# Performance work log

Measured on AMD Instinct MI355X. Metric: run time of the kernel, lower is better.

The kernel has to match this reference:

```python
"""Two-layer hybrid decoder trunk (parallel gated token mixers, Griffin-style merge).

Per layer i (pre-RMSNorm, plain residual adds):
  h = RMSNorm(x)
  z = h @ W_in                       single combined input projection whose columns are split into
       [conformer GLU value | conformer GLU gate | shortconv B | shortconv C | shortconv V |
        merge gate A | merge gate B]
  branch A (Conformer conv module): GLU -> causal depthwise conv (width 31) -> LayerNorm over
       channels -> swish -> pointwise projection to D_MODEL
  branch B (LFM2-style short conv): B * causal_dwconv_w3(C * V) -> projection to D_MODEL
  merge: sigmoid(gA) * yA + sigmoid(gB) * yB, then one output projection W_o, residual add
  channel mixer: RMSNorm -> up-projection to (gate, value) -> causal depthwise conv (width 3) on
       the gate path -> GELU(gate) * value -> down-projection, residual add
  per-layer embedding: x += sigmoid(RMSNorm(x) @ W_pg) * (p[i] @ W_p)
Final RMSNorm.

Inputs: x (BATCH, SEQ, D_MODEL) f32, p (DEPTH, BATCH, SEQ, PLE_DIM) f32, stacked per-layer weights.
Output: (BATCH, SEQ, D_MODEL).
"""
import jax, jax.numpy as jnp
from jax import lax

D_MODEL = 1024
BATCH = 2
SEQ = 8192
DEPTH = 2

PLE_DIM = 256
D_CONF = D_MODEL // 2
D_SC = D_MODEL // 2
CONF_KERNEL = 31
SC_KERNEL = 3
FFN_KERNEL = 3
D_FF = 2816
EPS = 1e-6

W_IN_COLS = 2 * D_CONF + 3 * D_SC + 2 * D_MODEL


def rmsnorm(x, g):
    xf = x.astype(jnp.float32)
    y = xf * lax.rsqrt(jnp.mean(xf * xf, axis=-1, keepdims=True) + EPS)
    return (y * g.astype(jnp.float32)).astype(x.dtype)


def layernorm(x, g, b):
    xf = x.astype(jnp.float32)
    mu = jnp.mean(xf, axis=-1, keepdims=True)
    var = jnp.mean(jnp.square(xf - mu), axis=-1, keepdims=True)
    y = (xf - mu) * lax.rsqrt(var + EPS)
    return (y * g.astype(jnp.float32) + b.astype(jnp.float32)).astype(x.dtype)


def causal_dwconv(u, w):
    """Causal depthwise conv over positions. u: (B, S, C), w: (K, C); w[K-1] hits position t."""
    k, c = w.shape
    return lax.conv_general_dilated(
        u, w[:, None, :].astype(u.dtype),
        window_strides=(1,), padding=[(k - 1, 0)],
        dimension_numbers=("NWC", "WIO", "NWC"),
        feature_group_count=c)


def setup_inputs(seed: int = 0) -> dict:
    key = jax.random.key(seed)
    ks = jax.random.split(key, 24)
    f32 = jnp.float32

    def dense(k, shape, fan_in):
        return jax.random.normal(k, shape, f32) * (fan_in ** -0.5)

    def gain(k, shape):
        return 1.0 + 0.05 * jax.random.normal(k, shape, f32)

    def small(k, shape):
        return 0.02 * jax.random.normal(k, shape, f32)

    L = DEPTH
    return {
        "x": jax.random.normal(ks[0], (BATCH, SEQ, D_MODEL), f32),
        "p": jax.random.normal(ks[1], (DEPTH, BATCH, SEQ, PLE_DIM), f32),
        "g_mix": gain(ks[2], (L, D_MODEL)),
        "w_in": dense(ks[3], (L, D_MODEL, W_IN_COLS), D_MODEL),
        "b_gate": small(ks[4], (L, 2 * D_MODEL)),
        "conv_a_w": dense(ks[5], (L, CONF_KERNEL, D_CONF), CONF_KERNEL),
        "conv_a_b": small(ks[6], (L, D_CONF)),
        "ln_a_g": gain(ks[7], (L, D_CONF)),
        "ln_a_b": small(ks[8], (L, D_CONF)),
        "w_a_out": dense(ks[9], (L, D_CONF, D_MODEL), D_CONF),
        "conv_b_w": dense(ks[10], (L, SC_KERNEL, D_SC), SC_KERNEL),
        "w_b_out": dense(ks[11], (L, D_SC, D_MODEL), D_SC),
        "w_o": dense(ks[12], (L, D_MODEL, D_MODEL), D_MODEL),
        "g_ffn": gain(ks[13], (L, D_MODEL)),
        "w_up": dense(ks[14], (L, D_MODEL, 2 * D_FF), D_MODEL),
        "conv_f_w": dense(ks[15], (L, FFN_KERNEL, D_FF), FFN_KERNEL),
        "conv_f_b": small(ks[16], (L, D_FF)),
        "w_down": dense(ks[17], (L, D_FF, D_MODEL), D_FF),
        "g_ple": gain(ks[18], (L, D_MODEL)),
        "w_ple": dense(ks[19], (L, PLE_DIM, D_MODEL), PLE_DIM),
        "w_ple_gate": dense(ks[20], (L, D_MODEL, D_MODEL), D_MODEL),
        "g_final": gain(ks[21], (D_MODEL,)),
    }


def reference(x, p, g_mix, w_in, b_gate, conv_a_w, conv_a_b, ln_a_g, ln_a_b, w_a_out,
              conv_b_w, w_b_out, w_o, g_ffn, w_up, conv_f_w, conv_f_b, w_down,
              g_ple, w_ple, w_ple_gate, g_final):
    o1 = D_CONF
    o2 = o1 + D_CONF
    o3 = o2 + D_SC
    o4 = o3 + D_SC
    o5 = o4 + D_SC
    o6 = o5 + D_MODEL
    for i in range(DEPTH):
        h = rmsnorm(x, g_mix[i])
        z = jnp.einsum("bsd,dn->bsn", h, w_in[i])
        a_val, a_gt = z[..., :o1], z[..., o1:o2]
        sc_b, sc_c, sc_v = z[..., o2:o3], z[..., o3:o4], z[..., o4:o5]
        gate_logits = z[..., o5:] + b_gate[i]
        g_a = jax.nn.sigmoid(gate_logits[..., :D_MODEL])
        g_b = jax.nn.sigmoid(gate_logits[..., D_MODEL:])

        a = a_val * jax.nn.sigmoid(a_gt)
        a = causal_dwconv(a, conv_a_w[i]) + conv_a_b[i]
        a = jax.nn.silu(layernorm(a, ln_a_g[i], ln_a_b[i]))
        y_a = jnp.einsum("bsc,cd->bsd", a, w_a_out[i])

        s = sc_b * causal_dwconv(sc_c * sc_v, conv_b_w[i])
        y_b = jnp.einsum("bsc,cd->bsd", s, w_b_out[i])

        x = x + jnp.einsum("bsd,de->bse", g_a * y_a + g_b * y_b, w_o[i])

        h = rmsnorm(x, g_ffn[i])
        u = jnp.einsum("bsd,df->bsf", h, w_up[i])
        f_gate = causal_dwconv(u[..., :D_FF], conv_f_w[i]) + conv_f_b[i]
        f = jax.nn.gelu(f_gate, approximate=True) * u[..., D_FF:]
        x = x + jnp.einsum("bsf,fd->bsd", f, w_down[i])

        pg = jax.nn.sigmoid(jnp.einsum("bsd,de->bse", rmsnorm(x, g_ple[i]), w_ple_gate[i]))
        x = x + pg * jnp.einsum("bsk,kd->bsd", p[i], w_ple[i])

    return rmsnorm(x, g_final)
```

## Files before the change

### kernel.hip

```cpp
#ifndef EMU
#include <hip/hip_runtime.h>
#include <cstdio>
#include <cstdint>
#define HD __host__ __device__ __forceinline__
#else
#include <cstdio>
#include <cstdint>
#include <cmath>
#include <cstring>
#define HD inline
#endif

#ifndef SEQ_LEN
#define SEQ_LEN 8192
#endif
constexpr int BATCH = 2, SEQ = SEQ_LEN, D = 1024, M = BATCH * SEQ;
constexpr int DC = 512, DSC = 512, NIN = 4608, DFF = 2816, NUP = 2 * DFF, PLE = 256, CKA = 31, NLAYER = 2;
constexpr float EPS = 1e-6f;
constexpr int NQ_UP = (M + 61) / 62;
constexpr int NT_UP = (NQ_UP + 3) / 4;

typedef unsigned short bf16_t;
typedef short bf16x8 __attribute__((ext_vector_type(8)));
typedef float f32x4 __attribute__((ext_vector_type(4)));
// ... 8 lines not shown
#if defined(__HIP_DEVICE_COMPILE__)
    unsigned r; asm volatile("v_cvt_pk_bf16_f32 %0, %1, %2" : "=v"(r) : "v"(lo), "v"(hi)); return r;
#else
    return f2bf(lo) | (f2bf(hi) << 16);
#endif
}
HD float bf_lo(unsigned w) { return bits2f(w << 16); }
HD float bf_hi(unsigned w) { return bits2f(w & 0xffff0000u); }
HD float fexp2(float x) {
#if defined(__HIP_DEVICE_COMPILE__)
    return __builtin_amdgcn_exp2f(x);
#else
    return exp2f(x);
#endif
}
HD float frcp(float x) {
#if defined(__HIP_DEVICE_COMPILE__)
    return __builtin_amdgcn_rcpf(x);
#else
    return 1.0f / x;
#endif
}
HD float frsq(float x) {
#if defined(__HIP_DEVICE_COMPILE__)
    return __builtin_amdgcn_rsqf(x);
#else
    return 1.0f / sqrtf(x);
#endif
}
HD float sigm(float x) { return frcp(1.0f + fexp2(-1.44269504089f * x)); }
HD float gelu_tanh(float x) { const float y = x * (1.5957691216f + 0.0713548163f * x * x); return x * sigm(y); }
HD f32x4 sigm4(f32x4 v) { return (f32x4){sigm(v[0]), sigm(v[1]), sigm(v[2]), sigm(v[3])}; }
HD u32x4 pk8(f32x4 a, f32x4 b) { u32x4 w; w.x = pk2(a[0], a[1]); w.y = pk2(a[2], a[3]); w.z = pk2(b[0], b[1]); w.w = pk2(b[2], b[3]); return w; }
HD u32x2 pk4(f32x4 a) { u32x2 w; w.x = pk2(a[0], a[1]); w.y = pk2(a[2], a[3]); return w; }
HD f32x4 unpk_lo(u32x4 w) { return (f32x4){bf_lo(w.x), bf_hi(w.x), bf_lo(w.y), bf_hi(w.y)}; }
HD f32x4 unpk_hi(u32x4 w) { return (f32x4){bf_lo(w.z), bf_hi(w.z), bf_lo(w.w), bf_hi(w.w)}; }
HD f32x4 unpk4(u32x2 w) { return (f32x4){bf_lo(w.x), bf_hi(w.x), bf_lo(w.y), bf_hi(w.y)}; }
#if defined(__HIP_DEVICE_COMPILE__)
#define CFENCE() asm volatile("" ::: "memory")
#define LAUNDER(x) asm volatile("" : "+v"(x))
#else
#define CFENCE() do {} while (0)
#define LAUNDER(x) do {} while (0)
#endif
HD float hsum4(f32x4 a) { return (a[0] + a[1]) + (a[2] + a[3]); }

HD float row_rs(const float* SS, int g) {
    const f32x4* p = (const f32x4*)(SS + (size_t)g * 16);
    const f32x4 a = p[0], b = p[1], c = p[2], d = p[3];
    const float s = (hsum4(a) + hsum4(b)) + (hsum4(c) + hsum4(d));
    return frsq(s * (1.0f / (float)D) + EPS);
}

template <class Sh> HD float row_rs_q(const float* SS, int g, int fq, int lane, const Sh& sh) {
    float s = hsum4(*(const f32x4*)(SS + (size_t)g * 16 + fq * 4));
    s += sh(s, lane ^ 16); s += sh(s, lane ^ 32);
    return frsq(s * (1.0f / (float)D) + EPS);
}

HD int win_dst(int s) {
    if (s < 512) return 256 * (s >> 7) + (s & 127);
    if (s < 1024) { const int c = s - 512; return 256 * (c >> 7) + 128 + (c & 127); }
    if (s < 1536) return 2048 + (s - 1024);
    if (s < 2048) { const int c = s - 1536; return 256 * (4 + (c >> 7)) + (c & 127); }
    if (s < 2560) { const int c = s - 2048; return 256 * (4 + (c >> 7)) + 128 + (c & 127); }
    if (s < 3584) { const int c = s - 2560; return 256 * (10 + (c >> 7)) + (c & 127); }
    { const int c = s - 3584; return 256 * (10 + (c >> 7)) + 128 + (c & 127); }
}
HD int wup_dst(int s) { if (s < DFF) return 256 * (s >> 7) + (s & 127); const int c = s - DFF; return 256 * (c >> 7) + 128 + (c & 127); }

constexpr int BM = 256, BK = 64, HALF = 128, HTB = HALF * BK * 2  , STAGE_BYTES = 8 * HTB, NXCD = 8, WGM = 8;
struct Unit { int pm, pn; };
struct Gemm { const bf16_t* A; const bf16_t* Bt; int K; };
struct StaticOrder {
    int nM, nN, nwg, G, c;
    HD void init(int nM_, int nN_, int G_, int c_) { nM = nM_; nN = nN_; nwg = nM * nN; G = G_; c = c_; }
    HD bool next(int i, Unit& u) const {
        const long L = (long)i * G + c; if (L >= nwg) return false;
        int wgid = (int)L; { const int q = nwg / NXCD, r = nwg % NXCD, xcd = wgid % NXCD, off = wgid / NXCD; wgid = (xcd < r ? xcd * (q + 1) : r * (q + 1) + (xcd - r) * q) + off; }
        const int nig = WGM * nN, gid = wgid / nig, fm = gid * WGM, gsz = (nM - fm) < WGM ? (nM - fm) : WGM;
        u.pm = fm + ((wgid % nig) % gsz); u.pn = (wgid % nig) / gsz; return true;
    }
    HD void a_ready(const Unit&) const {}
    HD void done(const Unit&) const {}
};

typedef f32x4 Acc[2][2][4][2];

struct EpiE {
    static constexpr bool PERM = true, AFTER_DRAIN = false, HAS_MID = false; static constexpr int MID_T = -1;
    bf16_t* E;
    template <class Sh> HD void operator()(const Acc& acc, const Unit& u, int wr, int wc, int fr, int fq, const Sh&) const {
        const int cb = u.pn * 256 + wc * 32 + 8 * fq;
#pragma unroll
        for (int ai = 0; ai < 2; ++ai)
#pragma unroll
            for (int m = 0; m < 4; ++m) { const int g = u.pm * 256 + ai * 128 + wr * 64 + m * 16 + fr; bf16_t* rowp = E + (size_t)g * D + cb;
#pragma unroll
                for (int bj = 0; bj < 2; ++bj) *(u32x4*)(rowp + bj * 128) = pk8(acc[ai][bj][m][0], acc[ai][bj][m][1]); }
    }
    template <class Sh> HD void mid(Acc&, const Unit&, int, int, int, int, const Sh&) const {}
};

struct EpiIn {
    static constexpr bool PERM = true, AFTER_DRAIN = false, HAS_MID = false; static constexpr int MID_T = -1;
    const float* SS; const float* bgate; bf16_t *AGLU, *CV, *BS, *GR, *GB;
    template <class Sh> HD void operator()(const Acc& acc, const Unit& u, int wr, int wc, int fr, int fq, const Sh& sh) const {
        const int cb = wc * 32 + 8 * fq;
        const int pn = u.pn, grow = u.pm * 256 + wr * 64 + fr, lane = fq * 16 + fr;
        float rsv[2][4];
#pragma unroll
        for (int ai = 0; ai < 2; ++ai)
#pragma unroll
            for (int m = 0; m < 4; ++m) rsv[ai][m] = row_rs_q(SS, grow + ai * 128 + m * 16, fq, lane, sh);
        if (pn < 4) {
#pragma unroll
            for (int ai = 0; ai < 2; ++ai)
#pragma unroll
                for (int m = 0; m < 4; ++m) { const int g = grow + ai * 128 + m * 16; const float rs = rsv[ai][m];
                    *(u32x4*)(AGLU + (size_t)g * DC + pn * 128 + cb) = pk8((acc[ai][0][m][0] * rs) * sigm4(acc[ai][1][m][0] * rs), (acc[ai][0][m][1] * rs) * sigm4(acc[ai][1][m][1] * rs)); }
        } else if (pn < 8) {
#pragma unroll
            for (int ai = 0; ai < 2; ++ai)
#pragma unroll
                for (int m = 0; m < 4; ++m) { const int g = grow + ai * 128 + m * 16; const float r2 = rsv[ai][m] * rsv[ai][m];
                    *(u32x4*)(CV + (size_t)g * DSC + (pn - 4) * 128 + cb) = pk8(acc[ai][0][m][0] * acc[ai][1][m][0] * r2, acc[ai][0][m][1] * acc[ai][1][m][1] * r2); }
        } else if (pn < 10) {
#pragma unroll
            for (int ai = 0; ai < 2; ++ai)
#pragma unroll
                for (int m = 0; m < 4; ++m) { const int g = grow + ai * 128 + m * 16; const float rs = rsv[ai][m];
                    bf16_t* rowp = BS + (size_t)g * DSC + (pn - 8) * 256 + cb;
                    *(u32x4*)rowp = pk8(acc[ai][0][m][0] * rs, acc[ai][0][m][1] * rs); *(u32x4*)(rowp + 128) = pk8(acc[ai][1][m][0] * rs, acc[ai][1][m][1] * rs); }
        } else {
            const int t = pn - 10; const float* pa = bgate + t * 128 + cb; const float* pb = bgate + D + t * 128 + cb;
            const f32x4 ba0 = *(const f32x4*)pa, ba1 = *(const f32x4*)(pa + 4), bb0 = *(const f32x4*)pb, bb1 = *(const f32x4*)(pb + 4);
#pragma unroll
            for (int ai = 0; ai < 2; ++ai)
#pragma unroll
                for (int m = 0; m < 4; ++m) { const int g = grow + ai * 128 + m * 16; const float rs = rsv[ai][m];
                    const size_t o = (size_t)g * D + t * 128 + cb;
                    const f32x4 la0 = acc[ai][0][m][0] * rs + ba0, la1 = acc[ai][0][m][1] * rs + ba1, lb0 = acc[ai][1][m][0] * rs + bb0, lb1 = acc[ai][1][m][1] * rs + bb1;
                    f32x4 r0, r1, g0, g1;
#pragma unroll
                    for (int j = 0; j < 4; ++j) {
                        const float ea0 = fexp2(-1.44269504089f * la0[j]), eb0 = fexp2(-1.44269504089f * lb0[j]), ea1 = fexp2(-1.44269504089f * la1[j]), eb1 = fexp2(-1.44269504089f * lb1[j]);
                        g0[j] = frcp(1.0f + eb0); r0[j] = (1.0f + eb0) * frcp(1.0f + ea0); g1[j] = frcp(1.0f + eb1); r1[j] = (1.0f + eb1) * frcp(1.0f + ea1); }
                    *(u32x4*)(GR + o) = pk8(r0, r1); *(u32x4*)(GB + o) = pk8(g0, g1); }
        }
    }
    template <class Sh> HD void mid(Acc&, const Unit&, int, int, int, int, const Sh&) const {}
};

struct EpiMerge {
    static constexpr bool PERM = true, AFTER_DRAIN = false, HAS_MID = true; static constexpr int MID_T = 8;
    const bf16_t *GR, *GB; bf16_t* MG;
    template <class Sh> HD void mid(Acc& acc, const Unit& u, int wr, int wc, int fr, int fq, const Sh&) const {
        LAUNDER(fr); LAUNDER(fq);
        const int cb = u.pn * 256 + wc * 32 + 8 * fq;
#pragma unroll
        for (int ai = 0; ai < 2; ++ai)
#pragma unroll
            for (int m = 0; m < 4; ++m) { const int g = u.pm * 256 + ai * 128 + wr * 64 + m * 16 + fr; const bf16_t* rowp = GR + (size_t)g * D + cb;
#pragma unroll
                for (int bj = 0; bj < 2; ++bj) { const u32x4 w = *(const u32x4*)(rowp + bj * 128); acc[ai][bj][m][0] *= unpk_lo(w); acc[ai][bj][m][1] *= unpk_hi(w); CFENCE(); } }
    }
    template <class Sh> HD void operator()(const Acc& acc, const Unit& u, int wr, int wc, int fr, int fq, const Sh&) const {
        const int cb = u.pn * 256 + wc * 32 + 8 * fq;
#pragma unroll
        for (int ai = 0; ai < 2; ++ai)
#pragma unroll
            for (int m = 0; m < 4; ++m) { const int g = u.pm * 256 + ai * 128 + wr * 64 + m * 16 + fr; const size_t o = (size_t)g * D + cb;
#pragma unroll
                for (int bj = 0; bj < 2; ++bj) { const u32x4 w = *(const u32x4*)(GB + o + bj * 128);
                    *(u32x4*)(MG + o + bj * 128) = pk8(acc[ai][bj][m][0] * unpk_lo(w), acc[ai][bj][m][1] * unpk_hi(w)); } CFENCE(); }
    }
};

template <int MODE> struct EpiRes {
    static constexpr bool PERM = true, AFTER_DRAIN = false, HAS_MID = false; static constexpr int MID_T = -1;
    const bf16_t* xin; bf16_t* xout; float* ssout; const float* ssin; const bf16_t* E;
    template <class Sh> HD void operator()(const Acc& acc, const Unit& u, int wr, int wc, int fr, int fq, const Sh& sh) const {
        const int cb = u.pn * 256 + wc * 32 + 8 * fq; const int lane = fq * 16 + fr, grow = u.pm * 256 + wr * 64 + fr;
        float rsv[2][4];
        if (MODE == 1) {
#pragma unroll
            for (int ai = 0; ai < 2; ++ai)
#pragma unroll
                for (int m = 0; m < 4; ++m) rsv[ai][m] = row_rs_q(ssin, grow + ai * 128 + m * 16, fq, lane, sh);
        }
        constexpr int MB = MODE == 1 ? 2 : 4;
#pragma unroll
        for (int ai = 0; ai < 2; ++ai)
#pragma unroll
        for (int mh = 0; mh < 4; mh += MB) {
            u32x4 xi[MB][2], ev[MB][2];
#pragma unroll
            for (int mm = 0; mm < MB; ++mm)
#pragma unroll
                for (int bj = 0; bj < 2; ++bj) { const size_t o = (size_t)(grow + ai * 128 + (mh + mm) * 16) * D + cb + bj * 128; xi[mm][bj] = *(const u32x4*)(xin + o); if (MODE == 1) ev[mm][bj] = *(const u32x4*)(E + o); }
#pragma unroll
            for (int mm = 0; mm < MB; ++mm) {
                const int m = mh + mm, g = grow + ai * 128 + m * 16; float sq = 0.f;
#pragma unroll
                for (int bj = 0; bj < 2; ++bj) { const size_t o = (size_t)g * D + cb + bj * 128;
                    f32x4 v0 = acc[ai][bj][m][0], v1 = acc[ai][bj][m][1];
                    if (MODE == 1) { const float rs = rsv[ai][m]; v0 = sigm4(v0 * rs) * unpk_lo(ev[mm][bj]); v1 = sigm4(v1 * rs) * unpk_hi(ev[mm][bj]); }
                    const f32x4 x0 = unpk_lo(xi[mm][bj]) + v0, x1 = unpk_hi(xi[mm][bj]) + v1;
                    *(u32x4*)(xout + o) = pk8(x0, x1);
                    sq += ((x0[0] * x0[0] + x0[1] * x0[1]) + (x0[2] * x0[2] + x0[3] * x0[3])) + ((x1[0] * x1[0] + x1[1] * x1[1]) + (x1[2] * x1[2] + x1[3] * x1[3])); }
                sq += sh(sq, lane ^ 16); sq += sh(sq, lane ^ 32);
                if (fq == 0) ssout[(size_t)g * 16 + u.pn * 4 + wc] = sq;
            }
            CFENCE();
        }
    }
    template <class Sh> HD void mid(Acc&, const Unit&, int, int, int, int, const Sh&) const {}
};

struct EpiUp {
    static constexpr bool PERM = true, AFTER_DRAIN = false, HAS_MID = false; static constexpr int MID_T = -1;
    const float* SS; const float* cw; const float* cb_; bf16_t* F;
    template <class Sh> HD void operator()(const Acc& acc, const Unit& u, int wr, int wc, int fr, int fq, const Sh& sh) const {
        const int ch = u.pn * 128 + wc * 32 + 8 * fq;
        const int lane = fq * 16 + fr;
        float rsv[2][4];
#pragma unroll
        for (int ai = 0; ai < 2; ++ai)
#pragma unroll
            for (int m = 0; m < 4; ++m) { const int g = 62 * (4 * u.pm + 2 * ai + wr) - 2 + m * 16 + fr; rsv[ai][m] = row_rs_q(SS, g < 0 ? 0 : (g > M - 1 ? M - 1 : g), fq, lane, sh); }
        const f32x4 w0a = *(const f32x4*)(cw + ch), w0b = *(const f32x4*)(cw + ch + 4), w1a = *(const f32x4*)(cw + DFF + ch), w1b = *(const f32x4*)(cw + DFF + ch + 4);
        const f32x4 w2a = *(const f32x4*)(cw + 2 * DFF + ch), w2b = *(const f32x4*)(cw + 2 * DFF + ch + 4), bia = *(const f32x4*)(cb_ + ch), bib = *(const f32x4*)(cb_ + ch + 4);
#pragma unroll
        for (int ai = 0; ai < 2; ++ai) {
            const int q = 4 * u.pm + 2 * ai + wr;
            f32x4 pa = {0.f, 0.f, 0.f, 0.f}, pb = pa;
#pragma unroll
            for (int m = 0; m < 4; ++m) {
                const int rho = m * 16 + fr, g = 62 * q - 2 + rho; const int gc = g < 0 ? 0 : (g > M - 1 ? M - 1 : g);
                const float rs = rsv[ai][m];
                const f32x4 ga = acc[ai][0][m][0] * rs, gb = acc[ai][0][m][1] * rs, va = acc[ai][1][m][0] * rs, vb = acc[ai][1][m][1] * rs;
                f32x4 t1a, t1b, t2a, t2b;
#pragma unroll
                for (int j = 0; j < 4; ++j) {
                    t1a[j] = sh.ror1(fr == 15 ? pa[j] : ga[j]); t1b[j] = sh.ror1(fr == 15 ? pb[j] : gb[j]);
                    t2a[j] = sh.ror2(fr >= 14 ? pa[j] : ga[j]); t2b[j] = sh.ror2(fr >= 14 ? pb[j] : gb[j]);
                }
                pa = ga; pb = gb;
                const int t = gc % SEQ;
                if (t < 1) { t1a = (f32x4){0.f, 0.f, 0.f, 0.f}; t1b = t1a; }
                if (t < 2) { t2a = (f32x4){0.f, 0.f, 0.f, 0.f}; t2b = t2a; }
                const f32x4 fa = w2a * ga + w1a * t1a + w0a * t2a + bia, fb = w2b * gb + w1b * t1b + w0b * t2b + bib;
                f32x4 oa, ob;
#pragma unroll
                for (int j = 0; j < 4; ++j) { oa[j] = gelu_tanh(fa[j]) * va[j]; ob[j] = gelu_tanh(fb[j]) * vb[j]; }
                if (rho >= 2 && g < M) *(u32x4*)(F + (size_t)g * DFF + ch) = pk8(oa, ob);
            }
        }
    }
    template <class Sh> HD void mid(Acc&, const Unit&, int, int, int, int, const Sh&) const {}
};

#ifndef EMU
#define PG8_LAS __attribute__((address_space(3)))
#define GAS __attribute__((address_space(1)))
#define LAS __attribute__((address_space(3)))
typedef GAS unsigned gu32;
#define RLX_AGENT __ATOMIC_RELAXED, __HIP_MEMORY_SCOPE_AGENT
#define LDS_WAIT() asm volatile("s_waitcnt lgkmcnt(0)" ::: "memory")
#define VM_WAIT() asm volatile("s_waitcnt vmcnt(0)" ::: "memory")
#ifndef ROR_DPP
#define ROR_DPP 1
#endif
struct ShflDev {
    __device__ __forceinline__ float operator()(float v, int src) const { return __shfl(v, src, 64); }
#if ROR_DPP
    __device__ __forceinline__ float ror1(float v) const { return __builtin_bit_cast(float, __builtin_amdgcn_update_dpp(0, __builtin_bit_cast(int, v), 0x121, 0xf, 0xf, false)); }
    __device__ __forceinline__ float ror2(float v) const { return __builtin_bit_cast(float, __builtin_amdgcn_update_dpp(0, __builtin_bit_cast(int, v), 0x122, 0xf, 0xf, false)); }
#else
    __device__ __forceinline__ float ror1(float v) const { const int l = threadIdx.x & 63; return __shfl(v, (l & 48) | ((l + 15) & 15), 64); }
    __device__ __forceinline__ float ror2(float v) const { const int l = threadIdx.x & 63; return __shfl(v, (l & 48) | ((l + 14) & 15), 64); }
#endif
};
// ... 45 lines not shown
    S.a_ready(cur);
    if constexpr (SP2) {
        PG8_STAGE(PG8_SB(0, 0), cB, voffB); PG8_STAGE(PG8_SB(0, 1), cB + hstepB, voffB); PG8_STAGE(PG8_SA(0, 0), cA, voffA); PG8_STAGE(PG8_SA(0, 1), cA + hstepA, voffA);
        if (wr == 1) PG8_BAR;
        PG8_WAIT_V(2); PG8_BAR;
        PG8_STAGE(PG8_SB(1, 0), cB + kstep, voffB); PG8_STAGE(PG8_SA(1, 0), cA + kstep, voffA); PG8_STAGE(PG8_SB(1, 1), cB + hstepB + kstep, voffB);
        PG8_WAIT_V(6); PG8_BAR;
    } else {
        PG8_STAGE(PG8_SB(0, 0), cB, voffB); PG8_STAGE(PG8_SA(0, 0), cA, voffA); PG8_STAGE(PG8_SB(0, 1), cB + hstepB, voffB); PG8_STAGE(PG8_SA(0, 1), cA + hstepA, voffA);
        if (wr == 1) PG8_BAR;
        PG8_WAIT_V(4); PG8_BAR;
        PG8_STAGE(PG8_SB(1, 0), cB + kstep, voffB); PG8_STAGE(PG8_SA(1, 0), cA + kstep, voffA); PG8_STAGE(PG8_SB(1, 1), cB + hstepB + kstep, voffB);
        PG8_WAIT_V(6); PG8_BAR;
    }
    for (;;) {
        const bool has_next = S.next(ui + 1, nxt);
        const char* nA = has_next ? (const char*)g.A + (size_t)nxt.pm * tstepA : cA; const char* nB = has_next ? (const char*)g.Bt + (size_t)nxt.pn * tstepB : cB;
        for (int t = 0; t < nt; t += 2) {
            const bool last = (t == nt - 2);
            if constexpr (Epi::HAS_MID) { if (t == Epi::MID_T) E.mid(acc, cur, wr, wc, fr, fq, ShflDev{}); }
            const char* a1 = cA + (size_t)(t + 1) * kstep;
            const char* a2 = last ? nA : cA + (size_t)(t + 2) * kstep; const char* b2 = last ? nB : cB + (size_t)(t + 2) * kstep;
            const char* a3 = a2 + kstep; const char* b3 = b2 + kstep;
            if (last && has_next) S.a_ready(nxt);
            if constexpr (SP2) {
            PG8_LDB(B0, 0, 0); PG8_LDB(B1, 0, 1); PG8_SCHED; PG8_LDA(At, 0, 0); PG8_STAGE(PG8_SA(1, 1), a1 + hstepA, voffA);
            PG8_WAIT_V(8); PG8_WAIT_L(0); PG8_BAR; PG8_MMA(0, 0, At, B0); PG8_MMA(0, 1, At, B1); PG8_BAR; PG8_SCHED;
            PG8_LDA(At, 0, 1); PG8_STAGE(PG8_SB(0, 0), b2, voffB); PG8_STAGE(PG8_SB(0, 1), b2 + hstepB, voffB); PG8_STAGE(PG8_SA(0, 0), a2, voffA);
            PG8_WAIT_V(8); PG8_WAIT_L(0); PG8_BAR; PG8_MMA(1, 0, At, B0); PG8_MMA(1, 1, At, B1); PG8_BAR; PG8_SCHED;
            PG8_LDB(B0, 1, 0); PG8_LDB(B1, 1, 1); PG8_SCHED; PG8_LDA(At, 1, 0); PG8_STAGE(PG8_SA(0, 1), a2 + hstepA, voffA);
            PG8_WAIT_V(8); PG8_WAIT_L(0); PG8_BAR; PG8_MMA(0, 0, At, B0); PG8_MMA(0, 1, At, B1); PG8_BAR; PG8_SCHED;
            PG8_LDA(At, 1, 1); PG8_STAGE(PG8_SB(1, 0), b3, voffB); PG8_STAGE(PG8_SB(1, 1), b3 + hstepB, voffB); PG8_STAGE(PG8_SA(1, 0), a3, voffA);
            PG8_WAIT_V(8); PG8_WAIT_L(0); PG8_BAR; PG8_MMA(1, 0, At, B0); PG8_MMA(1, 1, At, B1); PG8_BAR; PG8_SCHED;
            } else {
            PG8_LDB(B0, 0, 0); PG8_SCHED; PG8_LDA(At, 0, 0); PG8_STAGE(PG8_SA(1, 1), a1 + hstepA, voffA);
            PG8_WAIT_L(8); PG8_BAR; PG8_WAIT_L(0); PG8_MMA(0, 0, At, B0); PG8_BAR; PG8_SCHED;
            PG8_LDB(B1, 0, 1); PG8_STAGE(PG8_SB(0, 0), b2, voffB);
            PG8_BAR; PG8_WAIT_L(0); PG8_MMA(0, 1, At, B1); PG8_BAR;
            PG8_LDA(At, 0, 1); PG8_STAGE(PG8_SA(0, 0), a2, voffA);
            PG8_BAR; PG8_WAIT_L(0); PG8_MMA(1, 0, At, B0); PG8_BAR; PG8_SCHED;
            PG8_STAGE(PG8_SB(0, 1), b2 + hstepB, voffB);
            PG8_WAIT_V(6); PG8_BAR; PG8_MMA(1, 1, At, B1); PG8_BAR;
            PG8_LDB(B0, 1, 0); PG8_SCHED; PG8_LDA(At, 1, 0); PG8_STAGE(PG8_SA(0, 1), a2 + hstepA, voffA);
            PG8_WAIT_L(8); PG8_BAR; PG8_WAIT_L(0); PG8_MMA(0, 0, At, B0); PG8_BAR; PG8_SCHED;
            PG8_LDB(B1, 1, 1); PG8_STAGE(PG8_SB(1, 0), b3, voffB);
            PG8_BAR; PG8_WAIT_L(0); PG8_MMA(0, 1, At, B1); PG8_BAR;
            PG8_LDA(At, 1, 1); PG8_STAGE(PG8_SA(1, 0), a3, voffA);
            PG8_BAR; PG8_WAIT_L(0); PG8_MMA(1, 0, At, B0); PG8_BAR; PG8_SCHED;
            PG8_STAGE(PG8_SB(1, 1), b3 + hstepB, voffB);
            PG8_WAIT_V(6); PG8_BAR; PG8_MMA(1, 1, At, B1); PG8_BAR;
            }
        }
        if constexpr (ALIGN_EPI) { if (wr == 0) PG8_BAR; }
        if constexpr (!Epi::AFTER_DRAIN) { E(acc, cur, wr, wc, fr, fq, ShflDev{}); S.done(cur); }
        if (!has_next) break;
#pragma unroll
        for (int a = 0; a < 2; ++a)
#pragma unroll
            for (int b = 0; b < 2; ++b)
#pragma unroll
                for (int m = 0; m < 4; ++m)
#pragma unroll
                    for (int n = 0; n < 2; ++n) acc[a][b][m][n] = (f32x4){0.f, 0.f, 0.f, 0.f};
        cur = nxt; cA = nA; cB = nB; ++ui;
        if constexpr (ALIGN_EPI) { if (wr == 1) PG8_BAR; }
    }
    PG8_WAIT_V(0);
    if constexpr (!ALIGN_EPI) { if (wr == 0) PG8_BAR; }
    PG8_BAR;
#undef PG8_SA
#undef PG8_SB
#undef PG8_STAGE
#undef PG8_LDA
#undef PG8_LDB
#undef PG8_MMA
#undef PG8_WAIT_V
#undef PG8_WAIT_L
#undef PG8_BAR
#undef PG8_SCHED
}

constexpr int NWAVES = 8;
#ifndef MK_PER_PHASE
#define MK_PER_PHASE 0
#endif
constexpr int N_PHASES = 7 * NLAYER + 2;

constexpr size_t MiB = 1u << 20;
constexpr size_t WS_CTL = 0, CTL_ZERO_BYTES = 64 * 1024;
constexpr size_t WS_SS0 = 1 * MiB, WS_SS1 = 2 * MiB;
constexpr size_t WS_WB = 3 * MiB;
constexpr size_t WB_WIN = 0, WB_WAB = WB_WIN + (size_t)NIN * D, WB_WO = WB_WAB + (size_t)D * D, WB_WUP = WB_WO + (size_t)D * D, WB_WDN = WB_WUP + (size_t)NUP * D,
                 WB_WPG = WB_WDN + (size_t)D * DFF, WB_WPL = WB_WPG + (size_t)D * D, WB_END = WB_WPL + (size_t)D * PLE;
static_assert(WB_END * 2 == 32 * MiB, "weight copies fill 32 MiB");
constexpr size_t WS_PB = 35 * MiB;
constexpr size_t WS_XB = 44 * MiB;
constexpr size_t WS_ACT = 77 * MiB;
constexpr size_t WS_AGLU = WS_ACT, WS_CV = WS_ACT + 16 * MiB, WS_BS = WS_ACT + 32 * MiB, WS_GR = WS_ACT + 48 * MiB, WS_GB = WS_ACT + 80 * MiB,
                 WS_A2S = WS_ACT + 112 * MiB, WS_E = WS_ACT + 144 * MiB, WS_END = WS_ACT + 176 * MiB;
constexpr size_t WS_MG = WS_AGLU;
constexpr size_t WS_F = WS_ACT;
constexpr size_t WS_XB2 = WS_A2S;
static_assert(WS_END <= 256 * MiB && WS_F + (size_t)M * DFF * 2 <= WS_A2S && WS_XB + (size_t)(M + 256) * D * 2 <= WS_ACT, "d_ws map");
constexpr size_t OUT_XB2 = 0, OUT_WB1 = 32 * MiB;
static_assert(NLAYER == 2, "one layer's weight copies live in d_ws, the other's in d_out");
constexpr int CW_BAR = 4096;

// ... 98 lines not shown
        u32x4 o; o.x = pk2(s[0 * 33], s[1 * 33]); o.y = pk2(s[2 * 33], s[3 * 33]); o.z = pk2(s[4 * 33], s[5 * 33]); o.w = pk2(s[6 * 33], s[7 * 33]);
        *(GAS u32x4*)(WT + (size_t)(drow + n) * ldt + kofs + k0 + 8 * c) = o; }
    LDS_WAIT(); asm volatile("" ::: "memory");
}
struct CvPtrs { const float *x, *p, *g_mix, *w_in, *w_a, *w_b, *w_o, *g_ffn, *w_up, *w_dn, *g_ple, *w_pl, *w_pg; };
__device__ __forceinline__ void cv_p(Frame& F, int layer, const float* p) {
    const GAS f32x4* src = (const GAS f32x4*)(p + (size_t)layer * M * PLE); GAS u32x2* dst = (GAS u32x2*)(F.ws + WS_PB);
    const int gt = F.vcu * (NWAVES * 64) + F.tid, NT = F.G * NWAVES * 64;
    for (int i = gt; i < M * PLE / 4; i += 4 * NT) {
        f32x4 v[4];
#pragma unroll
        for (int j = 0; j < 4; ++j) { const int ii = i + j * NT; v[j] = src[ii < M * PLE / 4 ? ii : i]; }
#pragma unroll
        for (int j = 0; j < 4; ++j) { const int ii = i + j * NT; if (ii < M * PLE / 4) dst[ii] = pk4(v[j]); }
    }
}
__device__ __forceinline__ void cv_phase(Frame& F, const CvPtrs& P) {
    LAS float* scr = (LAS float*)(F.lds + RING_OFF + F.wave * 16384);
    const int gw = F.vcu * NWAVES + F.wave, NGW = F.G * NWAVES;
    constexpr int I_IN = (D / 64) * (NIN / 32), I_A = (DC / 64) * (D / 32), I_O = (D / 64) * (D / 32), I_UP = (D / 64) * (NUP / 32), I_DN = (DFF / 64) * (D / 32), I_PL = (PLE / 64) * (D / 32);
    constexpr int NITEMS = I_IN + 2 * I_A + I_O + I_UP + I_DN + I_O + I_PL;
    for (int it = gw; it < NLAYER * NITEMS; it += NGW) {
        const int layer = it / NITEMS; int r = it % NITEMS;
        bf16_t* WB = layer == 0 ? (bf16_t*)(F.ws + WS_WB) : (bf16_t*)((unsigned char*)F.out + OUT_WB1);
        if (r < I_IN) { const int nblk = NIN / 32, kb = r / nblk, nb = r % nblk; cv_item(P.w_in + (size_t)layer * D * NIN, NIN, P.g_mix + layer * D, WB + WB_WIN, D, 0, win_dst(32 * nb), kb, nb, scr, F.lane); continue; } r -= I_IN;
        if (r < I_A)  { const int nblk = D / 32, kb = r / nblk, nb = r % nblk; cv_item(P.w_a + (size_t)layer * DC * D, D, nullptr, WB + WB_WAB, D, 0, 32 * nb, kb, nb, scr, F.lane); continue; } r -= I_A;
        if (r < I_A)  { const int nblk = D / 32, kb = r / nblk, nb = r % nblk; cv_item(P.w_b + (size_t)layer * DSC * D, D, nullptr, WB + WB_WAB, D, DC, 32 * nb, kb, nb, scr, F.lane); continue; } r -= I_A;
        if (r < I_O)  { const int nblk = D / 32, kb = r / nblk, nb = r % nblk; cv_item(P.w_o + (size_t)layer * D * D, D, nullptr, WB + WB_WO, D, 0, 32 * nb, kb, nb, scr, F.lane); continue; } r -= I_O;
        if (r < I_UP) { const int nblk = NUP / 32, kb = r / nblk, nb = r % nblk; cv_item(P.w_up + (size_t)layer * D * NUP, NUP, P.g_ffn + layer * D, WB + WB_WUP, D, 0, wup_dst(32 * nb), kb, nb, scr, F.lane); continue; } r -= I_UP;
        if (r < I_DN) { const int nblk = D / 32, kb = r / nblk, nb = r % nblk; cv_item(P.w_dn + (size_t)layer * DFF * D, D, nullptr, WB + WB_WDN, DFF, 0, 32 * nb, kb, nb, scr, F.lane); continue; } r -= I_DN;
        if (r < I_O)  { const int nblk = D / 32, kb = r / nblk, nb = r % nblk; cv_item(P.w_pg + (size_t)layer * D * D, D, P.g_ple + layer * D, WB + WB_WPG, D, 0, 32 * nb, kb, nb, scr, F.lane); continue; } r -= I_O;
        { const int nblk = D / 32, kb = r / nblk, nb = r % nblk; cv_item(P.w_pl + (size_t)layer * PLE * D, D, nullptr, WB + WB_WPL, PLE, 0, 32 * nb, kb, nb, scr, F.lane); }
    }
    cv_p(F, 0, P.p);
    for (int m0 = gw * 4; m0 < M; m0 += NGW * 4) {
        f32x4 v[4][4];
#pragma unroll
        for (int r = 0; r < 4; ++r)
#pragma unroll
            for (int j = 0; j < 4; ++j) v[r][j] = ((const GAS f32x4*)(P.x + (size_t)(m0 + r) * D) + F.lane)[64 * j];
#pragma unroll
        for (int r = 0; r < 4; ++r) {
            GAS u32x2* o8 = (GAS u32x2*)(F.ws + WS_XB + (size_t)(m0 + r) * D * 2) + F.lane; float s = 0.f;
#pragma unroll
            for (int j = 0; j < 4; ++j) { const f32x4 t = v[r][j]; s += (t[0] * t[0] + t[1] * t[1]) + (t[2] * t[2] + t[3] * t[3]); o8[64 * j] = pk4(t); }
            s = wave_sum(s);
            if (F.lane < 16) ((GAS float*)(F.ws + WS_SS0))[(size_t)(m0 + r) * 16 + F.lane] = F.lane == 0 ? s : 0.f;
        }
    }
}

constexpr int CO_R = 16;
template <int S> struct CoStep {
    static __device__ __forceinline__ void run(f32x2 (&acc)[CO_R], const f32x2 (&w)[CKA], const GAS unsigned* src, int g0, int t0, int cw) {
        const int ts = t0 - (CKA - 1) + S; const bool ok = ts >= 0;
        const unsigned wd = src[(size_t)(ok ? g0 - (CKA - 1) + S : g0) * (DC / 2) + cw];
        f32x2 a; a.x = ok ? bf_lo(wd) : 0.f; a.y = ok ? bf_hi(wd) : 0.f;
#pragma unroll
        for (int r = 0; r < CO_R; ++r) { constexpr int dummy = 0; (void)dummy; const int k = S - r; if (k >= 0 && k < CKA) acc[r] += w[k] * a; }
        CoStep<S + 1>::run(acc, w, src, g0, t0, cw);
    }
};
template <> struct CoStep<CO_R + CKA - 1> { static __device__ __forceinline__ void run(f32x2 (&)[CO_R], const f32x2 (&)[CKA], const GAS unsigned*, int, int, int) {} };
__device__ __forceinline__ void co_phase(Frame& F, int layer, const float* cwa_, const float* cba_, const float* lng_, const float* lnb_, const float* cwb_, const float* p_) {
    const int grp = F.tid >> 8, wv = (F.tid >> 6) & 3, c0 = wv * 128 + F.lane * 2;
    const float* cwa = cwa_ + (size_t)layer * CKA * DC; const float* cba = cba_ + layer * DC; const float* lng = lng_ + layer * DC; const float* lnb = lnb_ + layer * DC;
    const float* cwb = cwb_ + (size_t)layer * 3 * DSC;
    const GAS unsigned* AGLU = (const GAS unsigned*)(F.ws + WS_AGLU); const GAS unsigned* CVp = (const GAS unsigned*)(F.ws + WS_CV); const GAS unsigned* BSp = (const GAS unsigned*)(F.ws + WS_BS);
    GAS unsigned* A2S = (GAS unsigned*)(F.ws + WS_A2S);
    LAS f32x2* part = (LAS f32x2*)(F.lds + RING_OFF) + grp * (CO_R * 4);
    f32x2 w[CKA];
#pragma unroll
    for (int k = 0; k < CKA; ++k) w[k] = *(const f32x2*)(cwa + k * DC + c0);
    const f32x2 bias = *(const f32x2*)(cba + c0), lg = *(const f32x2*)(lng + c0), lb = *(const f32x2*)(lnb + c0);
    const f32x2 wb0 = *(const f32x2*)(cwb + c0), wb1 = *(const f32x2*)(cwb + DSC + c0), wb2 = *(const f32x2*)(cwb + 2 * DSC + c0);
    constexpr int NITEM = M / CO_R;
    const int ngrp = 2 * F.G;
    for (int it0 = 0; it0 < NITEM; it0 += ngrp) {
        const int it = it0 + F.vcu * 2 + grp; const bool live = it < NITEM;
        const int g0 = (live ? it : 0) * CO_R, t0 = g0 % SEQ;
        f32x2 acc[CO_R];
#pragma unroll
        for (int r = 0; r < CO_R; ++r) acc[r] = bias;
        CoStep<0>::run(acc, w, AGLU, g0, t0, c0 >> 1);
        {
            float vals[2 * CO_R];
#pragma unroll
            for (int r = 0; r < CO_R; ++r) { vals[r] = acc[r].x + acc[r].y; vals[CO_R + r] = acc[r].x * acc[r].x + acc[r].y * acc[r].y; }
#pragma unroll
            for (int half = CO_R, bit = 32; half >= 1; half >>= 1, bit >>= 1) {
                const bool up = (F.lane & bit) != 0;
#pragma unroll
                for (int i = 0; i < half; ++i) { const float send = up ? vals[i] : vals[i + half], keep = up ? vals[i + half] : vals[i]; vals[i] = keep + __shfl_xor(send, bit, 64); }
            }
            const float tot = vals[0] + __shfl_xor(vals[0], 1, 64);
            const int idx = (F.lane >> 1) & 31;
            if ((F.lane & 1) == 0) ((LAS float*)part)[((idx & (CO_R - 1)) * 4 + wv) * 2 + (idx >> 4)] = tot;
        }
        __syncthreads();
#pragma unroll
        for (int r = 0; r < CO_R; ++r) {
            const f32x2 p0 = part[r * 4 + 0], p1 = part[r * 4 + 1], p2 = part[r * 4 + 2], p3 = part[r * 4 + 3];
            const float mean = ((p0.x + p1.x) + (p2.x + p3.x)) * (1.0f / DC), ex2 = ((p0.y + p1.y) + (p2.y + p3.y)) * (1.0f / DC);
            const float var = fmaxf(ex2 - mean * mean, 0.f), rstd = frsq(var + EPS);
            float y0 = (acc[r].x - mean) * rstd * lg.x + lb.x, y1 = (acc[r].y - mean) * rstd * lg.y + lb.y;
            y0 = y0 * sigm(y0); y1 = y1 * sigm(y1);
            if (live) A2S[(size_t)(g0 + r) * (D / 2) + (c0 >> 1)] = pk2(y0, y1);
        }
        {
            f32x2 c2 = {0.f, 0.f}, c1 = {0.f, 0.f};
            if (t0 >= 2) { const unsigned wd = CVp[(size_t)(g0 - 2) * (DSC / 2) + (c0 >> 1)]; c2 = (f32x2){bf_lo(wd), bf_hi(wd)}; }
            if (t0 >= 1) { const unsigned wd = CVp[(size_t)(g0 - 1) * (DSC / 2) + (c0 >> 1)]; c1 = (f32x2){bf_lo(wd), bf_hi(wd)}; }
#pragma unroll 8
            for (int r = 0; r < CO_R; ++r) {
                const unsigned wc_ = CVp[(size_t)(g0 + r) * (DSC / 2) + (c0 >> 1)], wb_ = BSp[(size_t)(g0 + r) * (DSC / 2) + (c0 >> 1)];
                const f32x2 c = {bf_lo(wc_), bf_hi(wc_)}, b = {bf_lo(wb_), bf_hi(wb_)};
                const f32x2 o = b * (wb0 * c2 + wb1 * c1 + wb2 * c);
                if (live) A2S[(size_t)(g0 + r) * (D / 2) + (DC >> 1) + (c0 >> 1)] = pk2(o.x, o.y);
                c2 = c1; c1 = c;
            }
        }
        __syncthreads();
    }    if (layer + 1 < NLAYER) cv_p(F, layer + 1, p_);
}

__device__ __forceinline__ void final_phase(Frame& F, const float* g_final) {
    const int gw = F.vcu * NWAVES + F.wave, NGW = F.G * NWAVES;
    const float* SS = (const float*)(F.ws + ((NLAYER & 1) ? WS_SS1 : WS_SS0));
    const f32x4* gf = (const f32x4*)g_final + F.lane;
    f32x4 gv[4];
#pragma unroll
    for (int j = 0; j < 4; ++j) gv[j] = gf[64 * j];
    for (int m = gw; m < M; m += NGW) {
        const float rs = row_rs(SS, m);
        const GAS u32x2* xr = (const GAS u32x2*)(F.ws + WS_XB2 + (size_t)m * D * 2) + F.lane; GAS f32x4* orow = (GAS f32x4*)(F.out + (size_t)m * D) + F.lane;
#pragma unroll
        for (int j = 0; j < 4; ++j) orow[64 * j] = unpk4(xr[64 * j]) * rs * gv[j];
    }
}

struct Args { const float* in[22]; float* out; unsigned char* ws; int ph_lo, ph_hi, li, pad; };
__global__ void __launch_bounds__(NWAVES * 64, 2) fwd_kernel(Args args) {
    extern __shared__ __attribute__((aligned(16))) unsigned char lds[];
    Frame F;
    F.lds = (LAS unsigned char*)lds;
    F.MISC = (volatile LAS unsigned*)(F.lds + MISC_OFF);
    F.tid = threadIdx.x; F.lane = F.tid & 63; F.wave = __builtin_amdgcn_readfirstlane(F.tid >> 6);
    F.G = gridDim.x; { const int bx = blockIdx.x; F.vcu = (F.G % 8 == 0) ? (bx % 8) * (F.G / 8) + bx / 8 : bx; }
    unsigned char* ws = args.ws; F.ws = ws; F.out = args.out;
    F.ctl = (gu32*)(ws + WS_CTL);
    for (int u = F.tid; u < (LDS_BYTES - LDSCTL_OFF) / 4; u += NWAVES * 64) ((LAS unsigned*)(F.lds + LDSCTL_OFF))[u] = 0u;
    __syncthreads();
    XcdBarrier bar; bar.bar = (unsigned*)(F.ctl + CW_BAR); bar.x = 0; bar.st = nullptr;
    if (!MK_PER_PHASE) bar = xcd_barrier_post((unsigned*)(F.ctl + CW_BAR), F.MISC + 8);

    const int lo = args.ph_lo, hi = args.ph_hi;
#ifndef DUP_MASK
#define DUP_MASK 0u
#endif
    const int qlo = lo + __builtin_popcount((unsigned)DUP_MASK & ((1u << lo) - 1u)), qhi = hi + __builtin_popcount((unsigned)DUP_MASK & ((1u << hi) - 1u));
    for (int q = qlo; q < qhi; ++q) {
        int p = 0; while (p + 1 + __builtin_popcount((unsigned)DUP_MASK & ((1u << (p + 1)) - 1u)) <= q) ++p;
        const int layer = p == 0 ? 0 : (p - 1) / 7, k = p == 0 ? 0 : (p - 1) % 7 + 1;
        { int tv = threadIdx.x; asm volatile("" : "+v"(tv)); F.tid = tv; F.lane = tv & 63; F.wave = __builtin_amdgcn_readfirstlane(tv >> 6); }
        const bf16_t* WB = layer == 0 ? (const bf16_t*)(ws + WS_WB) : (const bf16_t*)((unsigned char*)F.out + OUT_WB1);
        float* SSa = (float*)(ws + ((layer & 1) ? WS_SS1 : WS_SS0));
        float* SSb = (float*)(ws + ((layer & 1) ? WS_SS0 : WS_SS1));
#ifndef PHMASK
#define PHMASK 0x1ff
#endif
        if (p == N_PHASES - 1) { if (PHMASK & 0x100) final_phase(F, args.in[21]); }
        else if (k == 0) { if (PHMASK & 1) { const CvPtrs P{args.in[0], args.in[1], args.in[2], args.in[3], args.in[9], args.in[11], args.in[12], args.in[13], args.in[14], args.in[17], args.in[18], args.in[19], args.in[20]}; cv_phase(F, P); } }
        else if (k == 1) { if (PHMASK & 2) {
#ifndef NO_EG
            {
                Gemm g{(const bf16_t*)(ws + WS_PB), WB + WB_WPL, PLE}; StaticOrder S; S.init(M / BM, D / BM, F.G, (int)blockIdx.x);
                EpiE E{(bf16_t*)(ws + WS_E)};
                gemm_phase<EpiE, StaticOrder, false, true, false>(F.lds + RING_OFF, g, S, E);
            }
#endif
#ifndef NO_IN
            {
                Gemm g{layer == 0 ? (const bf16_t*)(ws + WS_XB) : (const bf16_t*)F.out, WB + WB_WIN, D};   StaticOrder S; S.init(M / BM, NIN / BM, F.G, (int)blockIdx.x);
                EpiIn E{SSa, args.in[4] + (size_t)layer * 2 * D, (bf16_t*)(ws + WS_AGLU), (bf16_t*)(ws + WS_CV), (bf16_t*)(ws + WS_BS), (bf16_t*)(ws + WS_GR), (bf16_t*)(ws + WS_GB)};
                gemm_phase<EpiIn, StaticOrder, true, true, false>(F.lds + RING_OFF, g, S, E);
            }
#endif
        } }
        else if (k == 2) { if (PHMASK & 4) co_phase(F, layer, args.in[5], args.in[6], args.in[7], args.in[8], args.in[10], args.in[1]); }
        else if (k == 3) { if (PHMASK & 8) {
// ... 55 lines not shown
```

Baseline: 1.438 ms.

## Batch global loads ahead of use in epilogues, conv phase, and final norm

```diff
diff --git a/kernel.hip b/kernel.hip
--- a/kernel.hip
+++ b/kernel.hip
@@ -84,10 +84,16 @@
     return frsq(s * (1.0f / (float)D) + EPS);
 }
 
-template <class Sh> HD float row_rs_q(const float* SS, int g, int fq, int lane, const Sh& sh) {
-    float s = hsum4(*(const f32x4*)(SS + (size_t)g * 16 + fq * 4));
-    s += sh(s, lane ^ 16); s += sh(s, lane ^ 32);
-    return frsq(s * (1.0f / (float)D) + EPS);
+template <class Sh, class RowFn> HD void load_rs8(float (&rsv)[2][4], const float* SS, int fq, int lane, const Sh& sh, const RowFn& rowfn) {
+    f32x4 q[2][4];
+#pragma unroll
+    for (int ai = 0; ai < 2; ++ai)
+#pragma unroll
+        for (int m = 0; m < 4; ++m) q[ai][m] = *(const f32x4*)(SS + (size_t)rowfn(ai, m) * 16 + fq * 4);
+#pragma unroll
+    for (int ai = 0; ai < 2; ++ai)
+#pragma unroll
+        for (int m = 0; m < 4; ++m) { float s = hsum4(q[ai][m]); s += sh(s, lane ^ 16); s += sh(s, lane ^ 32); rsv[ai][m] = frsq(s * (1.0f / (float)D) + EPS); }
 }
 
 HD int win_dst(int s) {
@@ -120,6 +126,7 @@
 typedef f32x4 Acc[2][2][4][2];
 
 struct EpiE {
+    static constexpr int EPI_ID = 1;
     static constexpr bool PERM = true, AFTER_DRAIN = false, HAS_MID = false; static constexpr int MID_T = -1;
     bf16_t* E;
     template <class Sh> HD void operator()(const Acc& acc, const Unit& u, int wr, int wc, int fr, int fq, const Sh&) const {
@@ -135,16 +142,14 @@
 };
 
 struct EpiIn {
+    static constexpr int EPI_ID = 2;
     static constexpr bool PERM = true, AFTER_DRAIN = false, HAS_MID = false; static constexpr int MID_T = -1;
     const float* SS; const float* bgate; bf16_t *AGLU, *CV, *BS, *GR, *GB;
     template <class Sh> HD void operator()(const Acc& acc, const Unit& u, int wr, int wc, int fr, int fq, const Sh& sh) const {
         const int cb = wc * 32 + 8 * fq;
         const int pn = u.pn, grow = u.pm * 256 + wr * 64 + fr, lane = fq * 16 + fr;
         float rsv[2][4];
-#pragma unroll
-        for (int ai = 0; ai < 2; ++ai)
-#pragma unroll
-            for (int m = 0; m < 4; ++m) rsv[ai][m] = row_rs_q(SS, grow + ai * 128 + m * 16, fq, lane, sh);
+        load_rs8(rsv, SS, fq, lane, sh, [&](int ai, int m) { return grow + ai * 128 + m * 16; });
         if (pn < 4) {
 #pragma unroll
             for (int ai = 0; ai < 2; ++ai)
@@ -185,42 +190,52 @@
 };
 
 struct EpiMerge {
+    static constexpr int EPI_ID = 3;
     static constexpr bool PERM = true, AFTER_DRAIN = false, HAS_MID = true; static constexpr int MID_T = 8;
     const bf16_t *GR, *GB; bf16_t* MG;
     template <class Sh> HD void mid(Acc& acc, const Unit& u, int wr, int wc, int fr, int fq, const Sh&) const {
         LAUNDER(fr); LAUNDER(fq);
-        const int cb = u.pn * 256 + wc * 32 + 8 * fq;
-#pragma unroll
-        for (int ai = 0; ai < 2; ++ai)
-#pragma unroll
-            for (int m = 0; m < 4; ++m) { const int g = u.pm * 256 + ai * 128 + wr * 64 + m * 16 + fr; const bf16_t* rowp = GR + (size_t)g * D + cb;
-#pragma unroll
-                for (int bj = 0; bj < 2; ++bj) { const u32x4 w = *(const u32x4*)(rowp + bj * 128); acc[ai][bj][m][0] *= unpk_lo(w); acc[ai][bj][m][1] *= unpk_hi(w); CFENCE(); } }
+        const int cb = u.pn * 256 + wc * 32 + 8 * fq, grow = u.pm * 256 + wr * 64 + fr;
+#pragma unroll
+        for (int ai = 0; ai < 2; ++ai) {
+            u32x4 w[4][2];
+#pragma unroll
+            for (int m = 0; m < 4; ++m)
+#pragma unroll
+                for (int bj = 0; bj < 2; ++bj) w[m][bj] = *(const u32x4*)(GR + (size_t)(grow + ai * 128 + m * 16) * D + cb + bj * 128);
+#pragma unroll
+            for (int m = 0; m < 4; ++m)
+#pragma unroll
+                for (int bj = 0; bj < 2; ++bj) { acc[ai][bj][m][0] *= unpk_lo(w[m][bj]); acc[ai][bj][m][1] *= unpk_hi(w[m][bj]); }
+            CFENCE();
+        }
     }
     template <class Sh> HD void operator()(const Acc& acc, const Unit& u, int wr, int wc, int fr, int fq, const Sh&) const {
-        const int cb = u.pn * 256 + wc * 32 + 8 * fq;
-#pragma unroll
-        for (int ai = 0; ai < 2; ++ai)
-#pragma unroll
-            for (int m = 0; m < 4; ++m) { const int g = u.pm * 256 + ai * 128 + wr * 64 + m * 16 + fr; const size_t o = (size_t)g * D + cb;
-#pragma unroll
-                for (int bj = 0; bj < 2; ++bj) { const u32x4 w = *(const u32x4*)(GB + o + bj * 128);
-                    *(u32x4*)(MG + o + bj * 128) = pk8(acc[ai][bj][m][0] * unpk_lo(w), acc[ai][bj][m][1] * unpk_hi(w)); } CFENCE(); }
+        const int cb = u.pn * 256 + wc * 32 + 8 * fq, grow = u.pm * 256 + wr * 64 + fr;
+#pragma unroll
+        for (int ai = 0; ai < 2; ++ai) {
+            u32x4 w[4][2];
+#pragma unroll
+            for (int m = 0; m < 4; ++m)
+#pragma unroll
+                for (int bj = 0; bj < 2; ++bj) w[m][bj] = *(const u32x4*)(GB + (size_t)(grow + ai * 128 + m * 16) * D + cb + bj * 128);
+#pragma unroll
+            for (int m = 0; m < 4; ++m)
+#pragma unroll
+                for (int bj = 0; bj < 2; ++bj) *(u32x4*)(MG + (size_t)(grow + ai * 128 + m * 16) * D + cb + bj * 128) = pk8(acc[ai][bj][m][0] * unpk_lo(w[m][bj]), acc[ai][bj][m][1] * unpk_hi(w[m][bj]));
+            CFENCE();
+        }
     }
 };
 
 template <int MODE> struct EpiRes {
+    static constexpr int EPI_ID = 6 + MODE;
     static constexpr bool PERM = true, AFTER_DRAIN = false, HAS_MID = false; static constexpr int MID_T = -1;
     const bf16_t* xin; bf16_t* xout; float* ssout; const float* ssin; const bf16_t* E;
     template <class Sh> HD void operator()(const Acc& acc, const Unit& u, int wr, int wc, int fr, int fq, const Sh& sh) const {
         const int cb = u.pn * 256 + wc * 32 + 8 * fq; const int lane = fq * 16 + fr, grow = u.pm * 256 + wr * 64 + fr;
         float rsv[2][4];
-        if (MODE == 1) {
-#pragma unroll
-            for (int ai = 0; ai < 2; ++ai)
-#pragma unroll
-                for (int m = 0; m < 4; ++m) rsv[ai][m] = row_rs_q(ssin, grow + ai * 128 + m * 16, fq, lane, sh);
-        }
+        if (MODE == 1) load_rs8(rsv, ssin, fq, lane, sh, [&](int ai, int m) { return grow + ai * 128 + m * 16; });
         constexpr int MB = MODE == 1 ? 2 : 4;
 #pragma unroll
         for (int ai = 0; ai < 2; ++ai)
@@ -251,16 +266,14 @@
 };
 
 struct EpiUp {
+    static constexpr int EPI_ID = 5;
     static constexpr bool PERM = true, AFTER_DRAIN = false, HAS_MID = false; static constexpr int MID_T = -1;
     const float* SS; const float* cw; const float* cb_; bf16_t* F;
     template <class Sh> HD void operator()(const Acc& acc, const Unit& u, int wr, int wc, int fr, int fq, const Sh& sh) const {
         const int ch = u.pn * 128 + wc * 32 + 8 * fq;
         const int lane = fq * 16 + fr;
         float rsv[2][4];
-#pragma unroll
-        for (int ai = 0; ai < 2; ++ai)
-#pragma unroll
-            for (int m = 0; m < 4; ++m) { const int g = 62 * (4 * u.pm + 2 * ai + wr) - 2 + m * 16 + fr; rsv[ai][m] = row_rs_q(SS, g < 0 ? 0 : (g > M - 1 ? M - 1 : g), fq, lane, sh); }
+        load_rs8(rsv, SS, fq, lane, sh, [&](int ai, int m) { const int g = 62 * (4 * u.pm + 2 * ai + wr) - 2 + m * 16 + fr; return g < 0 ? 0 : (g > M - 1 ? M - 1 : g); });
         const f32x4 w0a = *(const f32x4*)(cw + ch), w0b = *(const f32x4*)(cw + ch + 4), w1a = *(const f32x4*)(cw + DFF + ch), w1b = *(const f32x4*)(cw + DFF + ch + 4);
         const f32x4 w2a = *(const f32x4*)(cw + 2 * DFF + ch), w2b = *(const f32x4*)(cw + 2 * DFF + ch + 4), bia = *(const f32x4*)(cb_ + ch), bib = *(const f32x4*)(cb_ + ch + 4);
 #pragma unroll
@@ -412,7 +425,11 @@
             }
         }
         if constexpr (ALIGN_EPI) { if (wr == 0) PG8_BAR; }
-        if constexpr (!Epi::AFTER_DRAIN) { E(acc, cur, wr, wc, fr, fq, ShflDev{}); S.done(cur); }
+        if constexpr (!Epi::AFTER_DRAIN) { E(acc, cur, wr, wc, fr, fq, ShflDev{});
+#ifdef EPI2X
+            if (Epi::EPI_ID == EPI2X) { asm volatile("" ::: "memory"); E(acc, cur, wr, wc, fr, fq, ShflDev{}); }
+#endif
+            S.done(cur); }
         if (!has_next) break;
 #pragma unroll
         for (int a = 0; a < 2; ++a)
@@ -617,16 +634,15 @@
 
 constexpr int CO_R = 16;
 template <int S> struct CoStep {
-    static __device__ __forceinline__ void run(f32x2 (&acc)[CO_R], const f32x2 (&w)[CKA], const GAS unsigned* src, int g0, int t0, int cw) {
-        const int ts = t0 - (CKA - 1) + S; const bool ok = ts >= 0;
-        const unsigned wd = src[(size_t)(ok ? g0 - (CKA - 1) + S : g0) * (DC / 2) + cw];
-        f32x2 a; a.x = ok ? bf_lo(wd) : 0.f; a.y = ok ? bf_hi(wd) : 0.f;
-#pragma unroll
-        for (int r = 0; r < CO_R; ++r) { constexpr int dummy = 0; (void)dummy; const int k = S - r; if (k >= 0 && k < CKA) acc[r] += w[k] * a; }
-        CoStep<S + 1>::run(acc, w, src, g0, t0, cw);
-    }
-};
-template <> struct CoStep<CO_R + CKA - 1> { static __device__ __forceinline__ void run(f32x2 (&)[CO_R], const f32x2 (&)[CKA], const GAS unsigned*, int, int, int) {} };
+    static __device__ __forceinline__ void run(f32x2 (&acc)[CO_R], const f32x2 (&w)[CKA], const unsigned (&in)[CO_R + CKA - 1], int t0) {
+        const bool ok = t0 - (CKA - 1) + S >= 0;
+        f32x2 a; a.x = ok ? bf_lo(in[S]) : 0.f; a.y = ok ? bf_hi(in[S]) : 0.f;
+#pragma unroll
+        for (int r = 0; r < CO_R; ++r) { const int k = S - r; if (k >= 0 && k < CKA) acc[r] += w[k] * a; }
+        CoStep<S + 1>::run(acc, w, in, t0);
+    }
+};
+template <> struct CoStep<CO_R + CKA - 1> { static __device__ __forceinline__ void run(f32x2 (&)[CO_R], const f32x2 (&)[CKA], const unsigned (&)[CO_R + CKA - 1], int) {} };
 __device__ __forceinline__ void co_phase(Frame& F, int layer, const float* cwa_, const float* cba_, const float* lng_, const float* lnb_, const float* cwb_, const float* p_) {
     const int grp = F.tid >> 8, wv = (F.tid >> 6) & 3, c0 = wv * 128 + F.lane * 2;
     const float* cwa = cwa_ + (size_t)layer * CKA * DC; const float* cba = cba_ + layer * DC; const float* lng = lng_ + layer * DC; const float* lnb = lnb_ + layer * DC;
@@ -647,7 +663,12 @@
         f32x2 acc[CO_R];
 #pragma unroll
         for (int r = 0; r < CO_R; ++r) acc[r] = bias;
-        CoStep<0>::run(acc, w, AGLU, g0, t0, c0 >> 1);
+        {
+            unsigned in[CO_R + CKA - 1];
+#pragma unroll
+            for (int s = 0; s < CO_R + CKA - 1; ++s) { const int gr = (t0 - (CKA - 1) + s >= 0) ? g0 - (CKA - 1) + s : g0; in[s] = AGLU[(size_t)gr * (DC / 2) + (c0 >> 1)]; }
+            CoStep<0>::run(acc, w, in, t0);
+        }
         {
             float vals[2 * CO_R];
 #pragma unroll
@@ -673,16 +694,18 @@
             if (live) A2S[(size_t)(g0 + r) * (D / 2) + (c0 >> 1)] = pk2(y0, y1);
         }
         {
-            f32x2 c2 = {0.f, 0.f}, c1 = {0.f, 0.f};
-            if (t0 >= 2) { const unsigned wd = CVp[(size_t)(g0 - 2) * (DSC / 2) + (c0 >> 1)]; c2 = (f32x2){bf_lo(wd), bf_hi(wd)}; }
-            if (t0 >= 1) { const unsigned wd = CVp[(size_t)(g0 - 1) * (DSC / 2) + (c0 >> 1)]; c1 = (f32x2){bf_lo(wd), bf_hi(wd)}; }
-#pragma unroll 8
+            unsigned cvr[CO_R + 2], bsr[CO_R];
+#pragma unroll
+            for (int r = 0; r < CO_R + 2; ++r) { const int gr = (t0 - 2 + r >= 0) ? g0 - 2 + r : g0; cvr[r] = CVp[(size_t)gr * (DSC / 2) + (c0 >> 1)]; }
+#pragma unroll
+            for (int r = 0; r < CO_R; ++r) bsr[r] = BSp[(size_t)(g0 + r) * (DSC / 2) + (c0 >> 1)];
+#pragma unroll
             for (int r = 0; r < CO_R; ++r) {
-                const unsigned wc_ = CVp[(size_t)(g0 + r) * (DSC / 2) + (c0 >> 1)], wb_ = BSp[(size_t)(g0 + r) * (DSC / 2) + (c0 >> 1)];
-                const f32x2 c = {bf_lo(wc_), bf_hi(wc_)}, b = {bf_lo(wb_), bf_hi(wb_)};
-                const f32x2 o = b * (wb0 * c2 + wb1 * c1 + wb2 * c);
+                const bool ok2 = t0 + r >= 2, ok1 = t0 + r >= 1;
+                const f32x2 c2 = {ok2 ? bf_lo(cvr[r]) : 0.f, ok2 ? bf_hi(cvr[r]) : 0.f}, c1 = {ok1 ? bf_lo(cvr[r + 1]) : 0.f, ok1 ? bf_hi(cvr[r + 1]) : 0.f};
+                const f32x2 cc = {bf_lo(cvr[r + 2]), bf_hi(cvr[r + 2])}, b = {bf_lo(bsr[r]), bf_hi(bsr[r])};
+                const f32x2 o = b * (wb0 * c2 + wb1 * c1 + wb2 * cc);
                 if (live) A2S[(size_t)(g0 + r) * (D / 2) + (DC >> 1) + (c0 >> 1)] = pk2(o.x, o.y);
-                c2 = c1; c1 = c;
             }
         }
         __syncthreads();
@@ -696,11 +719,19 @@
     f32x4 gv[4];
 #pragma unroll
     for (int j = 0; j < 4; ++j) gv[j] = gf[64 * j];
-    for (int m = gw; m < M; m += NGW) {
-        const float rs = row_rs(SS, m);
-        const GAS u32x2* xr = (const GAS u32x2*)(F.ws + WS_XB2 + (size_t)m * D * 2) + F.lane; GAS f32x4* orow = (GAS f32x4*)(F.out + (size_t)m * D) + F.lane;
-#pragma unroll
-        for (int j = 0; j < 4; ++j) orow[64 * j] = unpk4(xr[64 * j]) * rs * gv[j];
+    for (int m0 = gw * 4; m0 < M; m0 += NGW * 4) {
+        u32x2 xv[4][4]; f32x4 sv[4][4];
+#pragma unroll
+        for (int r = 0; r < 4; ++r)
+#pragma unroll
+            for (int j = 0; j < 4; ++j) { xv[r][j] = ((const GAS u32x2*)(F.ws + WS_XB2 + (size_t)(m0 + r) * D * 2) + F.lane)[64 * j]; sv[r][j] = ((const f32x4*)(SS + (size_t)(m0 + r) * 16))[j]; }
+#pragma unroll
+        for (int r = 0; r < 4; ++r) {
+            const float s = (hsum4(sv[r][0]) + hsum4(sv[r][1])) + (hsum4(sv[r][2]) + hsum4(sv[r][3])); const float rs = frsq(s * (1.0f / (float)D) + EPS);
+            GAS f32x4* orow = (GAS f32x4*)(F.out + (size_t)(m0 + r) * D) + F.lane;
+#pragma unroll
+            for (int j = 0; j < 4; ++j) orow[64 * j] = unpk4(xv[r][j]) * rs * gv[j];
+        }
     }
 }
 
```

Result: faster. 1.331 ms (-7.4%).
